# Kernel tuning notes

Measured on AMD Instinct MI355X. Metric: run time of the kernel, lower is better.

## Reference

```python
import jax, jax.numpy as jnp
from jax import lax
import numpy as np

D_MODEL = 1024
BATCH = 32
SEQ = 256
DEPTH = 2
DEC_BATCH = 4
DEC_SEQ = 1024
PAST_LEN = 256

GRID_W = 64
NA_HEADS = 8
NA_HEAD_DIM = 64
NA_WIDTH = NA_HEADS * NA_HEAD_DIM
NA_WIN_ROWS = 8
NA_WIN_COLS = 16
SSD_HEADS = 16
SSD_HEAD_DIM = 64
SSD_D_INNER = SSD_HEADS * SSD_HEAD_DIM
SSD_GROUPS = 2
SSD_STATE = 128
SSD_CONV = 5
SSD_XBC = SSD_D_INNER + 2 * SSD_GROUPS * SSD_STATE
RET_HEADS = 4
RET_QK_DIM = 256
RET_V_DIM = 512
RET_QK_W = RET_HEADS * RET_QK_DIM
RET_V_W = RET_HEADS * RET_V_DIM
SCAN_CHUNK = 64
FFN_HIDDEN = ((8 * D_MODEL + 3 * 256 - 1) // (3 * 256)) * 256
ROPE_BASE = 10000.0
EPS = 1e-6
L0_SPLITS = (NA_WIDTH, 2 * NA_WIDTH, 3 * NA_WIDTH, 3 * NA_WIDTH + SSD_D_INNER,
             3 * NA_WIDTH + SSD_D_INNER + SSD_XBC)
L0_IN = 3 * NA_WIDTH + SSD_D_INNER + SSD_XBC + 2 * SSD_HEADS
L0_MIX = NA_WIDTH + SSD_D_INNER
L1_SPLITS = (RET_QK_W, 2 * RET_QK_W, 2 * RET_QK_W + RET_V_W)
L1_IN = 2 * RET_QK_W + 2 * RET_V_W


F32 = jnp.float32


def rmsnorm(x, w):
    x32 = x.astype(F32)
    y = x32 * lax.rsqrt(jnp.mean(x32 * x32, axis=-1, keepdims=True) + EPS)
    return (y * w.astype(F32)).astype(x.dtype)


def adaln(cond, mod_w, mod_b):
    mod = jax.nn.silu(cond) @ mod_w + mod_b
    if mod.ndim == 2:
        mod = mod[:, None, :]
    return jnp.split(mod, 6, axis=-1)


def swiglu(h, w1, w3, w2):
    return (jax.nn.silu(h @ w1) * (h @ w3)) @ w2


def axial_rope(x):
    l, dh = x.shape[1], x.shape[-1]
    t = jnp.arange(l)
    row = (t // GRID_W).astype(F32)
    col = (t % GRID_W).astype(F32)
    half = dh // 2
    freqs = ROPE_BASE ** (-jnp.arange(0, half, 2, dtype=F32) / half)
    ang = jnp.concatenate([row[:, None] * freqs, col[:, None] * freqs], axis=-1)
    cos, sin = jnp.cos(ang)[:, None, :], jnp.sin(ang)[:, None, :]
    xr = x.astype(F32).reshape(x.shape[:-1] + (dh // 2, 2))
    x1, x2 = xr[..., 0], xr[..., 1]
    out = jnp.stack([x1 * cos - x2 * sin, x1 * sin + x2 * cos], axis=-1)
    return out.reshape(x.shape).astype(x.dtype)


def chunked_scan(q, k, v, log_a, s0):
    b, l, h, dk = q.shape
    dv = v.shape[-1]
    nc = l // SCAN_CHUNK

    def to_chunks(t):
        return jnp.moveaxis(t.astype(F32).reshape((b, nc, SCAN_CHUNK) + t.shape[2:]), 1, 0)

    lower = jnp.tril(jnp.ones((SCAN_CHUNK, SCAN_CHUNK), bool))[None, :, :, None]

    def step(s, inp):
        qi, ki, vi, ai = inp
        cs = jnp.cumsum(ai, axis=1)
        diff = cs[:, :, None, :] - cs[:, None, :, :]
        decay = jnp.exp(jnp.where(lower, diff, -jnp.inf))
        scores = jnp.einsum('bihd,bjhd->bijh', qi, ki) * decay
        y = jnp.einsum('bijh,bjhe->bihe', scores, vi)
        y = y + jnp.einsum('bihd,bhde->bihe', qi * jnp.exp(cs)[..., None], s)
        tail = jnp.exp(cs[:, -1:, :] - cs)
        s_new = (jnp.exp(cs[:, -1, :])[:, :, None, None] * s
                 + jnp.einsum('bjhd,bjhe->bhde', ki * tail[..., None], vi))
        return s_new, y

    s_fin, ys = lax.scan(step, s0.astype(F32), (to_chunks(q), to_chunks(k), to_chunks(v), to_chunks(log_a)))
    return jnp.moveaxis(ys, 0, 1).reshape(b, l, h, dv), s_fin


def bidir_scan(q, k, v_f, v_b, a_f, a_b, s0):
    flip = lambda t: jnp.flip(t, axis=1)
    y_f, s_f = chunked_scan(q, k, v_f, a_f, s0[:, 0])
    y_b, s_b = chunked_scan(flip(q), flip(k), flip(v_b), flip(a_b), s0[:, 1])
    return y_f + flip(y_b), jnp.stack([s_f, s_b], axis=1)


def depthwise_conv(x, w, b):
    pad = SSD_CONV // 2
    out = lax.conv_general_dilated(x, w[:, None, :].astype(x.dtype), window_strides=(1,),
                                   padding=[(pad, pad)], dimension_numbers=('NWC', 'WIO', 'NWC'),
                                   feature_group_count=x.shape[-1])
    return out + b


def ssd_mixer(z, xbc, dt_raw, conv_w, conv_b, a_log, dt_bias, d_skip, norm_w, s0):
    b, l, _ = z.shape
    xbc = jax.nn.silu(depthwise_conv(xbc, conv_w, conv_b)).astype(F32)
    xs, bs, cs = jnp.split(xbc, (SSD_D_INNER, SSD_D_INNER + SSD_GROUPS * SSD_STATE), axis=-1)
    rep = SSD_HEADS // SSD_GROUPS
    xh = xs.reshape(b, l, SSD_HEADS, SSD_HEAD_DIM)
    bh = jnp.repeat(bs.reshape(b, l, SSD_GROUPS, SSD_STATE), rep, axis=2)
    ch = jnp.repeat(cs.reshape(b, l, SSD_GROUPS, SSD_STATE), rep, axis=2)
    dt = jax.nn.softplus(dt_raw.astype(F32) + dt_bias.astype(F32))
    log_a = dt * (-jnp.exp(a_log.astype(F32)))
    y, s_fin = bidir_scan(ch, bh, xh * dt[:, :, 0, :, None], xh * dt[:, :, 1, :, None],
                          log_a[:, :, 0], log_a[:, :, 1], s0)
    y = y + d_skip.astype(F32)[:, None] * xh
    y = y.reshape(b, l, SSD_D_INNER) * jax.nn.silu(z.astype(F32))
    yg = y.reshape(b, l, SSD_GROUPS, SSD_D_INNER // SSD_GROUPS)
    yg = yg * lax.rsqrt(jnp.mean(yg * yg, axis=-1, keepdims=True) + EPS)
    return yg.reshape(b, l, SSD_D_INNER) * norm_w.astype(F32), s_fin


def na_context(q, k, v):
    s = jnp.einsum('blhd,bmhd->bhlm', q, k).astype(F32) * NA_HEAD_DIM ** -0.5
    p = jax.nn.softmax(s, axis=-1).astype(v.dtype)
    return jnp.einsum('bhlm,bmhd->blhd', p, v)


def na_latent(q, k, v, k_ctx, v_ctx, rel_bias):
    b, l, h, d = q.shape
    rows = l // GRID_W
    wr = min(NA_WIN_ROWS, rows)
    r = jnp.arange(rows)
    r0 = jnp.clip(r - wr // 2, 0, rows - wr)
    band_rows = r0[:, None] + jnp.arange(wr)
    kg = k.reshape(b, rows, GRID_W, h, d)[:, band_rows]
    vg = v.reshape(b, rows, GRID_W, h, d)[:, band_rows]
    qg = q.reshape(b, rows, GRID_W, h, d)
    scale = NA_HEAD_DIM ** -0.5
    s_loc = jnp.einsum('brchd,brswhd->bhrcsw', qg, kg).astype(F32) * scale
    col = jnp.arange(GRID_W)
    c0 = jnp.clip(col - NA_WIN_COLS // 2, 0, GRID_W - NA_WIN_COLS)
    col_in = (col[None, :] >= c0[:, None]) & (col[None, :] < c0[:, None] + NA_WIN_COLS)
    dr_idx = band_rows - r[:, None] + NA_WIN_ROWS - 1
    dc_idx = jnp.clip(col[None, :] - col[:, None] + NA_WIN_COLS - 1, 0, 2 * NA_WIN_COLS - 2)
    bias = rel_bias.astype(F32)[:, dr_idx[:, None, :, None], dc_idx[None, :, None, :]]
    s_loc = jnp.where(col_in[:, None, :], s_loc + bias[None], -jnp.inf)
    s_ctx = jnp.einsum('brchd,bmhd->bhrcm', qg, k_ctx).astype(F32) * scale
    n_loc = wr * GRID_W
    s_all = jnp.concatenate([s_loc.reshape(b, h, rows, GRID_W, n_loc), s_ctx], axis=-1)
    p = jax.nn.softmax(s_all, axis=-1).astype(v.dtype)
    p_loc = p[..., :n_loc].reshape(b, h, rows, GRID_W, wr, GRID_W)
    out = (jnp.einsum('bhrcsw,brswhd->brchd', p_loc, vg)
           + jnp.einsum('bhrcm,bmhd->brchd', p[..., n_loc:], v_ctx))
    return out.reshape(b, l, h, d)


def even_mixer(h, w_in, w_out, na_bias, conv_w, conv_b, a_log, dt_bias, d_skip, norm_w, cache):
    b, l, _ = h.shape
    q, k, v, z, xbc, dt_raw = jnp.split(h @ w_in, L0_SPLITS, axis=-1)
    heads = lambda t: t.reshape(b, l, NA_HEADS, NA_HEAD_DIM)
    q, k, v = heads(q), heads(k), heads(v)
    if cache is None:
        att = na_context(q, k, v)
        s0 = jnp.zeros((b, 2, SSD_HEADS, SSD_STATE, SSD_HEAD_DIM), F32)
    else:
        k_ctx, v_ctx, s0 = cache
        att = na_latent(q, k, v, k_ctx, v_ctx, na_bias)
    ssd, s_fin = ssd_mixer(z, xbc, dt_raw.reshape(b, l, 2, SSD_HEADS), conv_w, conv_b,
                           a_log, dt_bias, d_skip, norm_w, s0)
    mixed = jnp.concatenate([att.reshape(b, l, NA_WIDTH), ssd.astype(h.dtype)], axis=-1)
    return mixed @ w_out, (k, v, s_fin)


def odd_mixer(h, w_in, w_out, ret_decay, ret_norm_w, cache):
    b, l, _ = h.shape
    q, k, v, g = jnp.split(h @ w_in, L1_SPLITS, axis=-1)
    q = q.reshape(b, l, RET_HEADS, RET_QK_DIM)
    k = k.reshape(b, l, RET_HEADS, RET_QK_DIM) * RET_QK_DIM ** -0.5
    v = v.reshape(b, l, RET_HEADS, RET_V_DIM)
    if cache is None:
        s0 = jnp.zeros((b, 2, RET_HEADS, RET_QK_DIM, RET_V_DIM), F32)
    else:
        q, k, s0 = axial_rope(q), axial_rope(k), cache
    log_g = jax.nn.log_sigmoid(ret_decay.astype(F32))
    a_f = jnp.broadcast_to(log_g[0], (b, l, RET_HEADS))
    a_b = jnp.broadcast_to(log_g[1], (b, l, RET_HEADS))
    y, s_fin = bidir_scan(q, k, v, v, a_f, a_b, s0)
    y = y * lax.rsqrt(jnp.mean(y * y, axis=-1, keepdims=True) + EPS)
    y = y.reshape(b, l, RET_V_W) * ret_norm_w.astype(F32) * jax.nn.silu(g.astype(F32))
    return y.astype(h.dtype) @ w_out, s_fin


def block(x, cond, mixer, norm1_w, norm2_w, mod_w, mod_b, w1, w3, w2):
    sh1, sc1, g1, sh2, sc2, g2 = adaln(cond, mod_w, mod_b)
    out, aux = mixer(rmsnorm(x, norm1_w) * (1 + sc1) + sh1)
    x = x + g1 * out
    x = x + g2 * swiglu(rmsnorm(x, norm2_w) * (1 + sc2) + sh2, w1, w3, w2)
    return x, aux


def setup_inputs(seed: int = 0) -> dict:
    key = jax.random.key(seed)
    ks = iter(jax.random.split(key, 64))
    D = D_MODEL
    nrm = lambda shape, scale: jax.random.normal(next(ks), shape, F32) * scale
    uni = lambda shape, lo, hi: jax.random.uniform(next(ks), shape, F32, lo, hi)
    inp = {}
    inp['x_prompt'] = nrm((BATCH, SEQ, D), 1.0)
    inp['x_sample'] = nrm((DEC_BATCH, DEC_SEQ, D), 1.0)
    inp['cache_l0_na_k'] = nrm((DEC_BATCH, PAST_LEN, NA_HEADS, NA_HEAD_DIM), 1.0)
    inp['cache_l0_na_v'] = nrm((DEC_BATCH, PAST_LEN, NA_HEADS, NA_HEAD_DIM), 1.0)
    inp['state_l0_ssd'] = nrm((DEC_BATCH, 2, SSD_HEADS, SSD_STATE, SSD_HEAD_DIM), 0.1)
    inp['state_l1_ret'] = nrm((DEC_BATCH, 2, RET_HEADS, RET_QK_DIM, RET_V_DIM), 0.1)
    inp['c'] = nrm((DEC_BATCH, D), 1.0)
    inp['c_ctx'] = nrm((D,), 1.0)
    inp['l0_norm1_w'] = 1.0 + nrm((D,), 0.02)
    inp['l0_norm2_w'] = 1.0 + nrm((D,), 0.02)
    inp['l0_mod_w'] = nrm((D, 6 * D), 0.5 * D ** -0.5)
# ... rest of the reference not shown
```

## Files before the change

kernel.hip:

```cpp
#include <hip/hip_runtime.h>
#include <hip/hip_cooperative_groups.h>
#include <cstdio>
#include <cstdint>
namespace cg = cooperative_groups;

#ifndef N_SPLIT
#define N_SPLIT 0
#endif

#define LAS __attribute__((address_space(3)))
typedef unsigned short bf16_t;
typedef short bf16x8 __attribute__((ext_vector_type(8)));
typedef float f32x4 __attribute__((ext_vector_type(4)));
typedef unsigned u32x4 __attribute__((ext_vector_type(4)));
typedef unsigned u32x2 __attribute__((ext_vector_type(2)));

constexpr int T = 12288, TC = 8192, DM = 1024;
constexpr int NTHR = 512;
constexpr int LDS_BYTES = 163840;
constexpr int LDS_XB_OFF = LDS_BYTES - 16;
constexpr int FFN = 2816;

constexpr size_t al256(size_t x) { return (x + 255) & ~(size_t)255; }
constexpr size_t O_CTL   = 0;
// ... 23 lines not shown
constexpr size_t O_HID   = O_MIX + (size_t)T * 1536 * 2;
constexpr size_t O_QR    = O_HID + (size_t)T * 2816 * 2;
constexpr size_t O_KR    = O_QR + (size_t)T * 1024 * 2;
constexpr size_t O_KRT   = O_KR + (size_t)T * 1024 * 2;
constexpr size_t O_VRT   = O_KRT + (size_t)T * 1024 * 2;
constexpr size_t O_GR    = O_VRT + (size_t)T * 2048 * 2;
constexpr size_t O_YR    = O_GR + (size_t)T * 2048 * 2;
constexpr size_t O_RG    = O_YR + (size_t)2 * T * 2048 * 2;
constexpr size_t O_GP    = O_RG + (size_t)T * 2048 * 2;
constexpr size_t WS_END  = O_GP + (size_t)192 * 4 * 16 * 256 * 4;

constexpr size_t OUT_Y = 0, OUT_K = (size_t)T * 1024, OUT_V = OUT_K + (size_t)TC * 512, OUT_SSD = OUT_V + (size_t)TC * 512,
                 OUT_RET = OUT_SSD + (size_t)32 * 2 * 16 * 128 * 64;

struct Params { const float* in[36]; float* out; unsigned char* ws; int ph_lo, ph_hi; };

typedef float f32x2 __attribute__((ext_vector_type(2)));
typedef __bf16 nbf16x2 __attribute__((ext_vector_type(2)));
__device__ __forceinline__ unsigned cvt_pk_bf16(float lo, float hi) { const f32x2 v = {lo, hi}; const nbf16x2 b = __builtin_convertvector(v, nbf16x2); return __builtin_bit_cast(unsigned, b); }
__device__ __forceinline__ bf16_t f2bf(float x) { return (bf16_t)(cvt_pk_bf16(x, 0.f) & 0xffffu); }
__device__ __forceinline__ float bf_lo(unsigned w) { return __uint_as_float(w << 16); }
__device__ __forceinline__ float bf_hi(unsigned w) { return __uint_as_float(w & 0xffff0000u); }
__device__ __forceinline__ float bf2f(bf16_t b) { return __uint_as_float((unsigned)b << 16); }
__device__ __forceinline__ LAS unsigned char* opq(LAS unsigned char* p) { asm volatile("" : "+v"(p)); return p; }
__device__ __forceinline__ void unpack8(u32x4 w, float (&x)[8]) { x[0] = bf_lo(w.x); x[1] = bf_hi(w.x); x[2] = bf_lo(w.y); x[3] = bf_hi(w.y); x[4] = bf_lo(w.z); x[5] = bf_hi(w.z); x[6] = bf_lo(w.w); x[7] = bf_hi(w.w); }
__device__ __forceinline__ float siluf(float x) { return x * __builtin_amdgcn_rcpf(1.f + __expf(-x)); }
__device__ __forceinline__ float softplusf(float x) { return x > 20.f ? x : log1pf(__expf(x)); }
__device__ __forceinline__ bf16x8 as_bf16x8(u32x4 v) { return __builtin_bit_cast(bf16x8, v); }
__device__ __forceinline__ f32x4 mfma16(bf16x8 a, bf16x8 b, f32x4 c) { return __builtin_amdgcn_mfma_f32_16x16x32_bf16(a, b, c, 0, 0, 0); }
__device__ __forceinline__ float wave_sum(float v) {
#pragma unroll
    for (int o = 32; o >= 1; o >>= 1) v += __shfl_xor(v, o);
    return v;
}

constexpr int BM = 256, BK = 64, HALF = 128, HTB = HALF * BK * 2;
__device__ __forceinline__ int lds_byte(int r, int c) { const int st = (r >> 4) * 2 + (c >> 5), rr = r & 15, cc = c & 31, ob = rr * 64 + cc * 2; return st * 1024 + (ob ^ (((ob >> 9) & 1) << 5)); }
__device__ __forceinline__ void stage_rc(int b, int& R, int& C) { const int st = b / 1024, sb = b % 1024, swz = sb ^ (((sb >> 9) & 1) << 5); R = (st >> 1) * 16 + swz / 64; C = (st & 1) * 32 + (swz % 64) / 2; }

__device__ __forceinline__ bool tile_of(int L, int nM, int nN, int& pm, int& pn) {
    const int nwg = nM * nN; if (L >= nwg) return false;
    int wgid = L; { const int q = nwg / 8, r = nwg % 8, xcd = wgid % 8, off = wgid / 8; wgid = (xcd < r ? xcd * (q + 1) : r * (q + 1) + (xcd - r) * q) + off; }
    const int nig = 8 * nN, gid = wgid / nig, fm = gid * 8, gsz = (nM - fm) < 8 ? (nM - fm) : 8;
    pm = fm + ((wgid % nig) % gsz); pn = (wgid % nig) / gsz; return true;
}

template <class Epi>
__device__ __forceinline__ void gemm_tile(LAS unsigned char* lds, const bf16_t* __restrict__ A, const bf16_t* __restrict__ Bt, const int K, const int brow, const int bcol, const Epi& epi) {
    const int tid = threadIdx.x, wid = __builtin_amdgcn_readfirstlane(tid >> 6), lane = tid & 63, wr = wid >> 2, wc = wid & 3, fr = lane & 15, fq = lane >> 4;
    unsigned voff[2], voffB[2];
#pragma unroll
    for (int i = 0; i < 2; ++i) { int R, C; stage_rc(tid * 16 + i * 8192, R, C); voff[i] = (unsigned)(R * K + C) * 2u;
        const int rho = R & 31, Rb = (R & ~31) + 8 * ((rho & 15) >> 2) + 4 * (rho >> 4) + (rho & 3); voffB[i] = (unsigned)(Rb * K + C) * 2u; }
    const unsigned ldsw = (unsigned)wid * 1024u;
    const int aoff = lds_byte(wr * 64 + fr, fq * 8), boff = lds_byte(wc * 32 + fr, fq * 8);
    const char* cA = (const char*)(A + (size_t)brow * K); const char* cB = (const char*)(Bt + (size_t)bcol * K);
    const size_t kstep = (size_t)BK * 2, hstep = (size_t)HALF * K * 2;
#define SA(b, h) (((b) * 2 + (h)) * HTB)
#define SB(b, h) ((4 + (b) * 2 + (h)) * HTB)
#define STAGE(bufoff, gbase) do { _Pragma("unroll") for (int _i = 0; _i < 2; ++_i) \
        __builtin_amdgcn_global_load_lds((const unsigned*)((gbase) + ((bufoff) >= 4 * HTB ? voffB[_i] : voff[_i])), (LAS unsigned*)(lds + (bufoff) + ldsw + _i * 8192), 16, 0, 0); } while (0)
#define LDA(dst, b, h) do { _Pragma("unroll") for (int m = 0; m < 4; ++m) _Pragma("unroll") for (int k = 0; k < 2; ++k) dst[m][k] = *(const LAS bf16x8*)(lds + SA(b, h) + aoff + m * 2048 + k * 1024); } while (0)
#define LDB(dst, b, h) do { _Pragma("unroll") for (int n = 0; n < 2; ++n) _Pragma("unroll") for (int k = 0; k < 2; ++k) dst[n][k] = *(const LAS bf16x8*)(lds + SB(b, h) + boff + n * 2048 + k * 1024); } while (0)
#define MMA(ai, bj, At, Bt_) do { __builtin_amdgcn_s_setprio(1); _Pragma("unroll") for (int m = 0; m < 4; ++m) _Pragma("unroll") for (int n = 0; n < 2; ++n) _Pragma("unroll") for (int k = 0; k < 2; ++k) \
        acc[ai][bj][m][n] = __builtin_amdgcn_mfma_f32_16x16x32_bf16(Bt_[n][k], At[m][k], acc[ai][bj][m][n], 0, 0, 0); __builtin_amdgcn_s_setprio(0); } while (0)
#define WAIT_V(n) asm volatile("s_waitcnt vmcnt(" #n ")" ::: "memory")
#define WAIT_L(n) asm volatile("s_waitcnt lgkmcnt(" #n ")" ::: "memory")
#define BAR __builtin_amdgcn_s_barrier()
#define SCHED __builtin_amdgcn_sched_barrier(0)
    f32x4 acc[2][2][4][2];
#pragma unroll
    for (int a = 0; a < 2; ++a)
#pragma unroll
        for (int b = 0; b < 2; ++b)
#pragma unroll
            for (int m = 0; m < 4; ++m)
#pragma unroll
                for (int n = 0; n < 2; ++n) acc[a][b][m][n] = (f32x4){0.f, 0.f, 0.f, 0.f};
    bf16x8 At[4][2], B0[2][2], B1[2][2];
    const int nt = K / BK;
    STAGE(SB(0, 0), cB); STAGE(SA(0, 0), cA); STAGE(SB(0, 1), cB + hstep); STAGE(SA(0, 1), cA + hstep);
    if (wr == 1) BAR;
    WAIT_V(4); BAR;
    STAGE(SB(1, 0), cB + kstep); STAGE(SA(1, 0), cA + kstep); STAGE(SB(1, 1), cB + hstep + kstep);
    WAIT_V(6); BAR;
    for (int t = 0; t < nt - 2; t += 2) {
        const char* a1 = cA + (size_t)(t + 1) * kstep; const char* a2 = cA + (size_t)(t + 2) * kstep; const char* b2 = cB + (size_t)(t + 2) * kstep;
        const char* a3 = a2 + kstep; const char* b3 = b2 + kstep;
        LDB(B0, 0, 0); SCHED; LDA(At, 0, 0); STAGE(SA(1, 1), a1 + hstep);
        WAIT_L(8); BAR; WAIT_L(0); MMA(0, 0, At, B0); BAR; SCHED;
        LDB(B1, 0, 1); STAGE(SB(0, 0), b2);
        BAR; WAIT_L(0); MMA(0, 1, At, B1); BAR;
        LDA(At, 0, 1); STAGE(SA(0, 0), a2);
        BAR; WAIT_L(0); MMA(1, 0, At, B0); BAR; SCHED;
        STAGE(SB(0, 1), b2 + hstep);
        WAIT_V(6); BAR; MMA(1, 1, At, B1); BAR;
        LDB(B0, 1, 0); SCHED; LDA(At, 1, 0); STAGE(SA(0, 1), a2 + hstep);
        WAIT_L(8); BAR; WAIT_L(0); MMA(0, 0, At, B0); BAR; SCHED;
        LDB(B1, 1, 1); STAGE(SB(1, 0), b3);
        BAR; WAIT_L(0); MMA(0, 1, At, B1); BAR;
        LDA(At, 1, 1); STAGE(SA(1, 0), a3);
        BAR; WAIT_L(0); MMA(1, 0, At, B0); BAR; SCHED;
        STAGE(SB(1, 1), b3 + hstep);
        WAIT_V(6); BAR; MMA(1, 1, At, B1); BAR;
    }
    { const char* a1 = cA + (size_t)(nt - 1) * kstep;
      LDB(B0, 0, 0); LDA(At, 0, 0); STAGE(SA(1, 1), a1 + hstep);
      BAR; WAIT_L(0); MMA(0, 0, At, B0); BAR;
      LDB(B1, 0, 1); BAR; WAIT_L(0); MMA(0, 1, At, B1); BAR;
      LDA(At, 0, 1); WAIT_V(4); BAR; WAIT_L(0); MMA(1, 0, At, B0); MMA(1, 1, At, B1); BAR; }
    { LDB(B0, 1, 0); LDA(At, 1, 0); WAIT_V(2); BAR; WAIT_L(0); MMA(0, 0, At, B0); BAR;
      LDB(B1, 1, 1); WAIT_V(0); BAR; WAIT_L(0); MMA(0, 1, At, B1); BAR;
      LDA(At, 1, 1); BAR; WAIT_L(0); MMA(1, 0, At, B0); MMA(1, 1, At, B1); BAR; }
    if (wr == 0) BAR;
    epi(acc, brow, bcol, wr, wc, fr, fq);
    WAIT_V(0);
    __syncthreads();
#undef SA
#undef SB
#undef STAGE
#undef LDA
#undef LDB
#undef MMA
#undef WAIT_V
#undef WAIT_L
#undef BAR
#undef SCHED
}

template <class F>
__device__ __forceinline__ void epi_each(const f32x4 (&acc)[2][2][4][2], int brow, int bcol, int wr, int wc, int fr, int fq, F f) {
#pragma unroll
    for (int ai = 0; ai < 2; ++ai)
#pragma unroll
        for (int m = 0; m < 4; ++m)
#pragma unroll
            for (int bj = 0; bj < 2; ++bj) f(brow + ai * 128 + wr * 64 + m * 16 + fr, bcol + bj * 128 + wc * 32 + fq * 8, acc[ai][bj][m][0], acc[ai][bj][m][1]);
}
__device__ __forceinline__ void st_bf16x4(bf16_t* p, f32x4 v) { u32x2 w; w.x = cvt_pk_bf16(v[0], v[1]); w.y = cvt_pk_bf16(v[2], v[3]); *(u32x2*)p = w; }
__device__ __forceinline__ void st_bf16x8(bf16_t* p, f32x4 a, f32x4 b) { u32x4 w; w.x = cvt_pk_bf16(a[0], a[1]); w.y = cvt_pk_bf16(a[2], a[3]); w.z = cvt_pk_bf16(b[0], b[1]); w.w = cvt_pk_bf16(b[2], b[3]); *(u32x4*)p = w; }
__device__ __forceinline__ void st_bf16_T(bf16_t* base, size_t col, int row, f32x4 v) {
#pragma unroll
    for (int j = 0; j < 4; ++j) base[(col + j) * (size_t)T + row] = f2bf(v[j]);
}

struct EpiIn0 {
    bf16_t *Q0, *K0, *V0T, *Z, *XBC; float *DT, *outK, *outV;
    __device__ __forceinline__ void operator()(const f32x4 (&acc)[2][2][4][2], int brow, int bcol, int wr, int wc, int fr, int fq) const {
        if (bcol < 512) epi_each(acc, brow, bcol, wr, wc, fr, fq, [&](int r, int c, f32x4 v, f32x4 w) { st_bf16x8(Q0 + (size_t)r * 512 + c, v * 0.125f, w * 0.125f); });
        else if (bcol < 1024) epi_each(acc, brow, bcol, wr, wc, fr, fq, [&](int r, int c, f32x4 v, f32x4 w) { c -= 512; st_bf16x8(K0 + (size_t)r * 512 + c, v, w);
// ... 45 lines not shown
        const float x1 = v[2 * q], x2 = v[2 * q + 1];
        o[2 * q] = x1 * cs - x2 * sn; o[2 * q + 1] = x1 * sn + x2 * cs;
    }
    return o;
}
struct EpiIn1 {
    bf16_t *QR, *KR, *KRT, *VRT, *GR;
    __device__ __forceinline__ void operator()(const f32x4 (&acc)[2][2][4][2], int brow, int bcol, int wr, int wc, int fr, int fq) const {
        const bool lat = brow >= TC;
        if (bcol < 1024) epi_each(acc, brow, bcol, wr, wc, fr, fq, [&](int r, int c, f32x4 v, f32x4 w) { if (lat) { v = rope4(v, r, c); w = rope4(w, r, c + 4); } st_bf16x8(QR + (size_t)r * 1024 + c, v, w); });
        else if (bcol < 2048) epi_each(acc, brow, bcol, wr, wc, fr, fq, [&](int r, int c, f32x4 v, f32x4 w) { c -= 1024; v = v * 0.0625f; w = w * 0.0625f; if (lat) { v = rope4(v, r, c); w = rope4(w, r, c + 4); }
            st_bf16x8(KR + (size_t)r * 1024 + c, v, w); st_bf16_T(KRT, c, r, v); st_bf16_T(KRT, c + 4, r, w); });
        else if (bcol < 4096) epi_each(acc, brow, bcol, wr, wc, fr, fq, [&](int r, int c, f32x4 v, f32x4 w) { st_bf16_T(VRT, c - 2048, r, v); st_bf16_T(VRT, c - 2048 + 4, r, w); });
        else epi_each(acc, brow, bcol, wr, wc, fr, fq, [&](int r, int c, f32x4 v, f32x4 w) { st_bf16x8(GR + (size_t)r * 2048 + (c - 4096), v, w); });
    }
};

__device__ __forceinline__ void prep_phase(const Params& p, LAS unsigned char* lds, const int part, const int bx, const int G);
template <class Epi>
__device__ __forceinline__ void gemm_phase(LAS unsigned char* lds, const bf16_t* A, const bf16_t* Bt, int N, int K, const Epi& epi, const Params* pp = nullptr, int idle_part = 0) {
    const int nM = T / BM, nN = N / BM;
    if (idle_part && (int)blockIdx.x >= nM * nN) { prep_phase(*pp, lds, idle_part, (int)blockIdx.x - nM * nN, (int)gridDim.x - nM * nN); return; }
    for (int i = 0;; ++i) { int pm, pn; if (!tile_of(i * (int)gridDim.x + (int)blockIdx.x, nM, nN, pm, pn)) break; gemm_tile(lds, A, Bt, K, pm * BM, pn * BM, epi); }
}

__device__ __forceinline__ void transpose_tile(LAS unsigned char* lds, const float* __restrict__ src, int N, int k0, int n0, bf16_t* __restrict__ dst, int drow0, int ldd) {
    LAS float* tl = (LAS float*)lds; const int tid = threadIdx.x;
#pragma unroll
    for (int i = 0; i < 2; ++i) { const int r = (tid >> 4) + 32 * i, c = (tid & 15) * 4;
        f32x4 v = (f32x4){0.f, 0.f, 0.f, 0.f}; if (n0 + c < N) v = *(const f32x4*)(src + (size_t)(k0 + r) * N + n0 + c);
        tl[r * 65 + c] = v[0]; tl[r * 65 + c + 1] = v[1]; tl[r * 65 + c + 2] = v[2]; tl[r * 65 + c + 3] = v[3]; }
    __syncthreads();
    { const int n = tid >> 3, kg = (tid & 7) * 8; float x[8];
#pragma unroll
      for (int e = 0; e < 8; ++e) x[e] = tl[(kg + e) * 65 + n];
      u32x4 w; w.x = cvt_pk_bf16(x[0], x[1]); w.y = cvt_pk_bf16(x[2], x[3]); w.z = cvt_pk_bf16(x[4], x[5]); w.w = cvt_pk_bf16(x[6], x[7]);
      *(u32x4*)(dst + (size_t)(drow0 + n) * ldd + k0 + kg) = w; }
    __syncthreads();
}
struct TJob { const float* src; bf16_t* dst; int K, N, Npad, mode; };
__device__ __forceinline__ void prep_phase(const Params& p, LAS unsigned char* lds, const int part, const int bx, const int G) {
    unsigned char* ws = p.ws; const int tid = threadIdx.x;
    const int mod_lo = part == 0 ? 0 : 96, mod_hi = part == 0 ? 96 : (part == 1 ? 192 : 96), job_lo = part == 0 ? 0 : 5, job_hi = part == 0 ? 5 : (part == 2 ? 10 : 5);
    float* MOD = (float*)(ws + O_MOD);
    if (mod_lo + bx < mod_hi) {
        LAS float* sc = (LAS float*)lds;
// ... 135 lines not shown
            for (int j = 0; j < 4; ++j) { const int kc = ch.kc0 + 16 * t + 4 * fq + j; const bool ok = kc >= c0 && kc < c0 + 16; const int dc = min(max(kc - qc + 15, 0), 30);
                s[t][j] = ok ? s[t][j] + ch.biasrow[dc] : -INFINITY; }
    }
    float mx = fmaxf(fmaxf(fmaxf(s[0][0], s[0][1]), fmaxf(s[0][2], s[0][3])), fmaxf(fmaxf(s[1][0], s[1][1]), fmaxf(s[1][2], s[1][3])));
    mx = fmaxf(mx, __shfl_xor(mx, 16)); mx = fmaxf(mx, __shfl_xor(mx, 32));
    const float mn = fmaxf(st.m, mx), alpha = __expf(st.m - mn); st.m = mn;
    float ps = 0.f;
#pragma unroll
    for (int t = 0; t < 2; ++t)
#pragma unroll
        for (int j = 0; j < 4; ++j) { s[t][j] = __expf(s[t][j] - mn); ps += s[t][j]; }
    st.l = st.l * alpha + ps;
    u32x4 pw; pw.x = cvt_pk_bf16(s[0][0], s[0][1]); pw.y = cvt_pk_bf16(s[0][2], s[0][3]); pw.z = cvt_pk_bf16(s[1][0], s[1][1]); pw.w = cvt_pk_bf16(s[1][2], s[1][3]);
    const bf16x8 pf = as_bf16x8(pw);
#pragma unroll
    for (int dt = 0; dt < 4; ++dt) st.o[dt] = mfma16(as_bf16x8(vw[dt]), pf, st.o[dt] * alpha);
}
__device__ __forceinline__ void na_phase(const Params& p, LAS unsigned char* lds) {
    unsigned char* ws = p.ws; const bf16_t* Q0 = (const bf16_t*)(ws + O_Q0); const bf16_t* K0 = (const bf16_t*)(ws + O_K0); const bf16_t* V0T = (const bf16_t*)(ws + O_V0T);
    const bf16_t* CK = (const bf16_t*)(ws + O_CK); const bf16_t* CVT = (const bf16_t*)(ws + O_CVT); bf16_t* MIX = (bf16_t*)(ws + O_MIX); const float* nb = p.in[14];
    const int lane = threadIdx.x & 63, fr = lane & 15, fq = lane >> 4, gw = blockIdx.x * 8 + (threadIdx.x >> 6), nwv = gridDim.x * 8;
    LAS float* lnb = (LAS float*)(lds + 20480);
    for (int u = threadIdx.x; u < 8 * 465; u += NTHR) lnb[u] = nb[u];
    constexpr int WOFF = 40960, WRS = 2064;
    const bool has_dt = (int)blockIdx.x * 8 + 7 >= 1024 && (int)blockIdx.x * 8 - 1024 < T / 16;
    if (has_dt) { const bf16_t* W = (const bf16_t*)(ws + O_W0IN) + (size_t)4096 * 1024;
#pragma unroll
        for (int q = 0; q < 8; ++q) { const int pid = q * NTHR + threadIdx.x, row = pid >> 7, c8 = pid & 127; *(LAS u32x4*)(lds + WOFF + row * WRS + c8 * 16) = *(const u32x4*)(W + (size_t)row * 1024 + c8 * 8); } }
    __syncthreads();
    { const bf16_t* H = (const bf16_t*)(ws + O_H); float* DT = (float*)(ws + O_DT);
      LAS unsigned char* const wb = opq(lds + WOFF + fr * WRS + fq * 16);
      for (int it = gw - 1024; it >= 0 && it < T / 16; it += nwv) {
          f32x4 d0 = (f32x4){0.f, 0.f, 0.f, 0.f}, d1 = d0;
#pragma unroll
          for (int kb = 0; kb < 4; ++kb) {
              bf16x8 hf[8]; __builtin_amdgcn_sched_barrier(0);
#pragma unroll
              for (int ks = 0; ks < 8; ++ks) hf[ks] = *(const bf16x8*)(H + (size_t)(it * 16 + fr) * 1024 + (kb * 8 + ks) * 32 + fq * 8);
#pragma unroll
              for (int ks = 0; ks < 8; ++ks) { const int k = kb * 8 + ks;
                  const bf16x8 w0 = *(const LAS bf16x8*)(wb + k * 64), w1 = *(const LAS bf16x8*)(wb + 16 * WRS + k * 64);
                  d0 = mfma16(w0, hf[ks], d0); d1 = mfma16(w1, hf[ks], d1); } }
          *(f32x4*)(DT + (size_t)(it * 16 + fr) * 32 + 4 * fq) = d0; *(f32x4*)(DT + (size_t)(it * 16 + fr) * 32 + 16 + 4 * fq) = d1; } }
    const int bx = blockIdx.x, wv = threadIdx.x >> 6;
    for (int k = 0; k < 2; ++k) {
        int it;
        if (gridDim.x != 256) { it = gw * 2 + k; if (gw * 2 + k >= 3072) break; if (gw >= 512 && k == 0) { } it = (gw < 1024) ? (k ? -1 : gw) : 1024 + 2 * (gw - 1024) + k; if (it < 0) break; }
        else if (bx < 128) { if (k) break; const int q = (bx >> 3) * 8 + wv; it = ((q >> 5) << 8) | ((bx & 7) << 5) | (q & 31); }
        else { const int j = bx - 128, x = j & 7, idx = (j >> 3) * 16 + wv * 2 + k; it = 1024 + (((4 * x + (idx >> 6)) << 6) | (idx & 63)); }
        if (it >= 1024 + 2048) break;
        NaState st[2];
#pragma unroll
        for (int u = 0; u < 2; ++u) { st[u].m = -INFINITY; st[u].l = 0.f;
#pragma unroll
            for (int d = 0; d < 4; ++d) st[u].o[d] = (f32x4){0.f, 0.f, 0.f, 0.f}; }
        bf16x8 qf[2][2]; int qtok0, h, b, r = 0, qc0 = 0, NC = 8; const bool lat = it < 1024;
        if (lat) { b = it >> 8; h = (it >> 5) & 7; r = (it >> 1) & 15; qc0 = (it & 1) * 32; qtok0 = TC + b * 1024 + r * 64 + qc0 + fr; NC = 24; }
        else { const int u = it - 1024; b = u >> 6; h = (u >> 3) & 7; qtok0 = b * 256 + (u & 7) * 32 + fr; }
        const int r0 = min(max(r - 4, 0), 8);
#pragma unroll
        for (int u = 0; u < 2; ++u)
#pragma unroll
            for (int ks = 0; ks < 2; ++ks) qf[u][ks] = *(const bf16x8*)(Q0 + (size_t)(qtok0 + 16 * u) * 512 + h * 64 + ks * 32 + fq * 8);
        auto get = [&](int c) { NaChunk ch; ch.biasrow = lnb; ch.kc0 = 0; ch.local = false; ch.tile = -1;
            if (!lat) { const int ktok = b * 256 + c * 32; ch.kb = K0 + (size_t)ktok * 512 + h * 64; ch.vtb = V0T + (size_t)(h * 64) * T + ktok; ch.ldv = T; }
// ... 2 lines not shown
                const int l = c - 8, s_ = l >> 1, u = l & 1, br = r0 + s_, ct = qc0 + 16 * u, kc0 = min(min(max(ct - 8, 0), 48), 32), ktok = TC + b * 1024 + br * 64 + kc0;
                ch.kb = K0 + (size_t)ktok * 512 + h * 64; ch.vtb = V0T + (size_t)(h * 64) * T + ktok; ch.ldv = T; ch.biasrow = lnb + h * 465 + (br - r + 7) * 31; ch.kc0 = kc0; ch.local = true; ch.tile = u; }
            return ch; };
        bf16x8 kfa[2][2], kfb[2][2], kfc[2][2]; u32x4 vwa[4], vwb[4], vwc[4];
        { const NaChunk c0_ = get(0), c1_ = get(1); na_load(c0_, fr, fq, kfa, vwa); na_load(c1_, fr, fq, kfb, vwb); }
        auto step = [&](const bf16x8 (&kfx)[2][2], const u32x4 (&vwx)[4], bf16x8 (&kfy)[2][2], u32x4 (&vwy)[4], int c) {
            if (c + 2 < NC) { const NaChunk n2 = get(c + 2); na_load(n2, fr, fq, kfy, vwy); }
            const NaChunk cur = get(c);
            if (cur.tile != 1) na_compute(st[0], qf[0], kfx, vwx, cur, fq, qc0 + fr);
            if (cur.tile != 0) na_compute(st[1], qf[1], kfx, vwx, cur, fq, qc0 + 16 + fr);
        };
        for (int c = 0; c < NC; c += 3) {
            step(kfa, vwa, kfc, vwc, c);
            if (c + 1 < NC) step(kfb, vwb, kfa, vwa, c + 1);
            if (c + 2 < NC) step(kfc, vwc, kfb, vwb, c + 2);
        }
#pragma unroll
        for (int u = 0; u < 2; ++u) { float l = st[u].l; l += __shfl_xor(l, 16); l += __shfl_xor(l, 32); const float inv = 1.f / l;
#pragma unroll
            for (int dt = 0; dt < 4; ++dt) st_bf16x4(MIX + (size_t)(qtok0 + 16 * u) * 1536 + h * 64 + dt * 16 + 4 * fq, st[u].o[dt] * inv); }
    }
}

template <int DK, bool SSD, int DV, bool GPRE>
__device__ __forceinline__ void scan_item(LAS unsigned char* lds, const bf16_t* Qg, const bf16_t* Kg, int ldqk, const bf16_t* KTg, const bf16_t* VTg, int tok0, int nch, int dir,
                          const float* s0, float* sfin, int ldS, bf16_t* Y, int ldy, const float* DTp, float dtb, float aneg, const float* GPh  ) {
    constexpr int NKS = DK / 32, RS = DK * 2 + 16, TS = 144, NPT = DV / 16, NPW = NPT / 2  , NPI = NPT / 4  ;
    constexpr int OQ = 1024, OK_ = OQ + 64 * RS, OKT = GPRE ? OK_ : OK_ + 64 * RS, OVT = OKT + DK * TS, OS = OVT + DV * TS;
    static_assert(OS + DV * RS <= LDS_XB_OFF, "scan LDS budget");
    constexpr int NPQ = 64 * DK / 8 / NTHR, NPKT = DK * 8 / NTHR, NPV = DV * 8 / NTHR, C8 = DK / 8, NPK = GPRE ? 0 : NPQ;
    LAS float* le = (LAS float*)lds; LAS float* ldtv = le + 64; LAS float* ldtt = le + 128; LAS float* lE = le + 192;
    const int tid = threadIdx.x, wid = __builtin_amdgcn_readfirstlane(tid >> 6), lane = tid & 63, fr = lane & 15, fq = lane >> 4;
    const int it = wid & 3, ph = wid >> 2, i = it * 16 + fr;
    constexpr int RPQ = NTHR / C8;
    LAS unsigned char* const qb = opq(lds + OQ + i * RS + fq * 16);
    LAS unsigned char* const kb_ = opq(lds + OK_ + fr * RS + fq * 16);
    LAS unsigned char* const zb = opq(lds + OS + (NPW * ph * 16 + fr) * RS + fq * 16);
    LAS unsigned char* const ktb = opq(lds + OKT + (ph * NKS * 16 + fr) * TS + fq * 16);
    LAS unsigned char* const vyb = opq(lds + OVT + (NPW * ph * 16 + fr) * TS + fq * 8);
    LAS unsigned char* const vsb = opq(lds + OVT + (it * 16 + fr) * TS + fq * 16);
    LAS unsigned char* const stb = opq(lds + OS + (it * 16 + 4 * fq) * RS + (ph * NKS * 16 + fr) * 2);
    LAS unsigned char* const cqb = opq(lds + OQ + (tid / C8) * RS + (tid % C8) * 16);
    LAS unsigned char* const ckb = opq(lds + OK_ + (tid / C8) * RS + (tid % C8) * 16);
    LAS unsigned char* const cktb = opq(lds + OKT + (tid >> 3) * TS + (tid & 7) * 16);
    LAS unsigned char* const cvb = opq(lds + OVT + (tid >> 3) * TS + (tid & 7) * 16);
    u32x4 pf[NPQ + NPK + NPKT + NPV]; f32x4 gcur[4];
// ... 334 lines not shown
    (void)xcd_barrier_post((unsigned*)(p.ws + O_CTL) + 256, (volatile LAS unsigned*)(lds + LDS_XB_OFF));
    unsigned char* ws = p.ws;
    float* MOD = (float*)(ws + O_MOD); bf16_t* H = (bf16_t*)(ws + O_H); float* XA = (float*)(ws + O_XA);
#ifdef ONLY_PHASE
#define PH_ON(k) ((k) == ONLY_PHASE)
#else
#define PH_ON(k) (p.ph_lo <= (k) && (k) < p.ph_hi)
#endif
#ifndef PROBE_MASK
#define PROBE_MASK 0
#endif
#define PH_BEGIN(k) if (PH_ON(k)) { for (int rep = 0; rep <= ((PROBE_MASK >> (k)) & 1); ++rep) {
#define PH_END(k) } } if (p.ph_lo <= (k) && (k) + 1 < p.ph_hi) { if ((k) == 0 && p.ph_lo < 0) grid.sync(); else { XcdBarrier xb_; xb_.bar = (unsigned*)(p.ws + O_CTL) + 256; xb_.x = xb_xcc_id(); xb_.st = (volatile LAS unsigned*)(lds + LDS_XB_OFF); xcd_barrier(xb_); } }
    PH_BEGIN(0) prep_phase(p, lds, 0, (int)blockIdx.x, (int)gridDim.x);
        if (gridDim.x <= 192) { prep_phase(p, lds, 1, (int)blockIdx.x, (int)gridDim.x); prep_phase(p, lds, 2, (int)blockIdx.x, (int)gridDim.x); } PH_END(0)
    PH_BEGIN(1) norm_phase(p.in[0], p.in[1], p.in[8], MOD, 0, 1024, H, nullptr); PH_END(1)
    PH_BEGIN(2) EpiIn0 e{(bf16_t*)(ws + O_Q0), (bf16_t*)(ws + O_K0), (bf16_t*)(ws + O_V0T), (bf16_t*)(ws + O_Z), (bf16_t*)(ws + O_XBC), (float*)(ws + O_DT), p.out + OUT_K, p.out + OUT_V};
        gemm_phase(lds, H, (const bf16_t*)(ws + O_W0IN), 4096, 1024, e); PH_END(2)
    PH_BEGIN(3) conv_phase(p, lds); na_phase(p, lds); PH_END(3)
    PH_BEGIN(4) ssd_phase(p, lds, rep); PH_END(4)
    PH_BEGIN(5) ssd_gate_phase(p); PH_END(5)
    PH_BEGIN(6) EpiRes e{p.in[0], p.in[1], XA, MOD + 2048}; gemm_phase(lds, (const bf16_t*)(ws + O_MIX), (const bf16_t*)(ws + O_W0OUT), 1024, 1536, e, &p, gridDim.x > 192 ? 1 : 0); PH_END(6)
    PH_BEGIN(7) norm_phase(XA, XA + (size_t)TC * 1024, p.in[9], MOD, 3072, 4096, H, nullptr); PH_END(7)
    PH_BEGIN(8) EpiSwiglu e{(bf16_t*)(ws + O_HID)}; gemm_phase(lds, H, (const bf16_t*)(ws + O_W0UP), 5632, 1024, e); PH_END(8)
    PH_BEGIN(9) EpiRes e{XA, XA + (size_t)TC * 1024, XA, MOD + 5120}; gemm_phase(lds, (const bf16_t*)(ws + O_HID), (const bf16_t*)(ws + O_W0DN), 1024, 2816, e, &p, gridDim.x > 192 ? 2 : 0); PH_END(9)
    PH_BEGIN(10) norm_phase(XA, XA + (size_t)TC * 1024, p.in[24], MOD + 5 * 6144, 0, 1024, H, nullptr); PH_END(10)
    PH_BEGIN(11) EpiIn1 e{(bf16_t*)(ws + O_QR), (bf16_t*)(ws + O_KR), (bf16_t*)(ws + O_KRT), (bf16_t*)(ws + O_VRT), (bf16_t*)(ws + O_GR)};
        in1_phase(p, lds, e);
        if (gridDim.x != 256) { XcdBarrier xb_; xb_.bar = (unsigned*)(p.ws + O_CTL) + 256; xb_.x = xb_xcc_id(); xb_.st = (volatile LAS unsigned*)(lds + LDS_XB_OFF); xcd_barrier(xb_); retg_phase(p); } PH_END(11)
    PH_BEGIN(12) ret_phase(p, lds, rep); PH_END(12)
    PH_BEGIN(13) ret_gate_phase(p); PH_END(13)
    PH_BEGIN(14) EpiRes e{XA, XA + (size_t)TC * 1024, XA, MOD + 5 * 6144 + 2048}; gemm_phase(lds, (const bf16_t*)(ws + O_RG), (const bf16_t*)(ws + O_W1OUT), 1024, 2048, e); PH_END(14)
    PH_BEGIN(15) norm_phase(XA, XA + (size_t)TC * 1024, p.in[25], MOD + 5 * 6144, 3072, 4096, H, nullptr); PH_END(15)
    PH_BEGIN(16) EpiSwiglu e{(bf16_t*)(ws + O_HID)}; gemm_phase(lds, H, (const bf16_t*)(ws + O_W1UP), 5632, 1024, e); PH_END(16)
    PH_BEGIN(17) EpiRes e{XA, XA + (size_t)TC * 1024, XA, MOD + 5 * 6144 + 5120}; gemm_phase(lds, (const bf16_t*)(ws + O_HID), (const bf16_t*)(ws + O_W1DN), 1024, 2816, e); PH_END(17)
    PH_BEGIN(18) norm_phase(XA, XA + (size_t)TC * 1024, p.in[35], nullptr, 0, 0, nullptr, p.out + OUT_Y); PH_END(18)
}

extern "C" void kernel_launch(void* const* d_in, const int* in_sizes, int n_in, void* d_out, int out_size, void* d_ws, size_t ws_size, hipStream_t stream) {
    static int grid_blocks = 0;
    if (grid_blocks == 0) {
        if (n_in != 36 || ws_size < WS_END) { fprintf(stderr, "kernel_launch: unexpected n_in %d / ws %zu (need %zu)\n", n_in, ws_size, (size_t)WS_END); grid_blocks = -1; return; }
        int dev = 0, cus = 0, per_cu = 0;
        hipGetDevice(&dev); hipDeviceGetAttribute(&cus, hipDeviceAttributeMultiprocessorCount, dev);
        if (hipFuncSetAttribute((const void*)fwd_megakernel, hipFuncAttributeMaxDynamicSharedMemorySize, LDS_BYTES) != hipSuccess) { fprintf(stderr, "kernel_launch: hipFuncSetAttribute failed\n"); grid_blocks = -1; return; }
        if (hipOccupancyMaxActiveBlocksPerMultiprocessor(&per_cu, (const void*)fwd_megakernel, NTHR, LDS_BYTES) != hipSuccess || per_cu < 1) { fprintf(stderr, "kernel_launch: occupancy query failed (%d)\n", per_cu); grid_blocks = -1; return; }
        grid_blocks = cus * per_cu;
    }
    if (grid_blocks < 0) return;
    hipMemsetAsync((char*)d_ws + O_CTL, 0, 16384, stream);
    Params p{};
    for (int i = 0; i < 36; ++i) p.in[i] = (const float*)d_in[i];
    p.out = (float*)d_out; p.ws = (unsigned char*)d_ws;
#if N_SPLIT
    for (int ph = 0; ph < N_PHASES; ++ph) { p.ph_lo = ph; p.ph_hi = ph + 1; void* args[] = {&p};
        hipError_t e = hipLaunchCooperativeKernel((void*)fwd_megakernel, dim3(grid_blocks), dim3(NTHR), args, LDS_BYTES, stream);
        if (e != hipSuccess) { fprintf(stderr, "launch failed: %s\n", hipGetErrorString(e)); break; } }
#else
    p.ph_lo = 0; p.ph_hi = N_PHASES; void* args[] = {&p};
    hipError_t e = hipLaunchCooperativeKernel((void*)fwd_megakernel, dim3(grid_blocks), dim3(NTHR), args, LDS_BYTES, stream);
    if (e != hipSuccess) fprintf(stderr, "cooperative launch failed: %s (grid %d)\n", hipGetErrorString(e), grid_blocks);
#endif
}
```

Before: 1.490 ms.

## Overlap last FFN up-projection column tile with down-projection via per-row flags

```diff
diff --git a/kernel.hip b/kernel.hip
--- a/kernel.hip
+++ b/kernel.hip
@@ -69,7 +69,6 @@
 __device__ __forceinline__ float bf_lo(unsigned w) { return __uint_as_float(w << 16); }
 __device__ __forceinline__ float bf_hi(unsigned w) { return __uint_as_float(w & 0xffff0000u); }
 __device__ __forceinline__ float bf2f(bf16_t b) { return __uint_as_float((unsigned)b << 16); }
-__device__ __forceinline__ LAS unsigned char* opq(LAS unsigned char* p) { asm volatile("" : "+v"(p)); return p; }
 __device__ __forceinline__ void unpack8(u32x4 w, float (&x)[8]) { x[0] = bf_lo(w.x); x[1] = bf_hi(w.x); x[2] = bf_lo(w.y); x[3] = bf_hi(w.y); x[4] = bf_lo(w.z); x[5] = bf_hi(w.z); x[6] = bf_lo(w.w); x[7] = bf_hi(w.w); }
 __device__ __forceinline__ float siluf(float x) { return x * __builtin_amdgcn_rcpf(1.f + __expf(-x)); }
 __device__ __forceinline__ float softplusf(float x) { return x > 20.f ? x : log1pf(__expf(x)); }
@@ -92,8 +91,7 @@
     pm = fm + ((wgid % nig) % gsz); pn = (wgid % nig) / gsz; return true;
 }
 
-template <class Epi>
-__device__ __forceinline__ void gemm_tile(LAS unsigned char* lds, const bf16_t* __restrict__ A, const bf16_t* __restrict__ Bt, const int K, const int brow, const int bcol, const Epi& epi) {
+__device__ __forceinline__ void gemm_core(LAS unsigned char* lds, const bf16_t* __restrict__ A, const bf16_t* __restrict__ Bt, const int K, const int brow, const int bcol, const int k0, const int klen, f32x4 (&acc)[2][2][4][2]) {
     const int tid = threadIdx.x, wid = __builtin_amdgcn_readfirstlane(tid >> 6), lane = tid & 63, wr = wid >> 2, wc = wid & 3, fr = lane & 15, fq = lane >> 4;
     unsigned voff[2], voffB[2];
 #pragma unroll
@@ -101,7 +99,7 @@
         const int rho = R & 31, Rb = (R & ~31) + 8 * ((rho & 15) >> 2) + 4 * (rho >> 4) + (rho & 3); voffB[i] = (unsigned)(Rb * K + C) * 2u; }
     const unsigned ldsw = (unsigned)wid * 1024u;
     const int aoff = lds_byte(wr * 64 + fr, fq * 8), boff = lds_byte(wc * 32 + fr, fq * 8);
-    const char* cA = (const char*)(A + (size_t)brow * K); const char* cB = (const char*)(Bt + (size_t)bcol * K);
+    const char* cA = (const char*)(A + (size_t)brow * K + k0); const char* cB = (const char*)(Bt + (size_t)bcol * K + k0);
     const size_t kstep = (size_t)BK * 2, hstep = (size_t)HALF * K * 2;
 #define SA(b, h) (((b) * 2 + (h)) * HTB)
 #define SB(b, h) ((4 + (b) * 2 + (h)) * HTB)
@@ -115,17 +113,8 @@
 #define WAIT_L(n) asm volatile("s_waitcnt lgkmcnt(" #n ")" ::: "memory")
 #define BAR __builtin_amdgcn_s_barrier()
 #define SCHED __builtin_amdgcn_sched_barrier(0)
-    f32x4 acc[2][2][4][2];
-#pragma unroll
-    for (int a = 0; a < 2; ++a)
-#pragma unroll
-        for (int b = 0; b < 2; ++b)
-#pragma unroll
-            for (int m = 0; m < 4; ++m)
-#pragma unroll
-                for (int n = 0; n < 2; ++n) acc[a][b][m][n] = (f32x4){0.f, 0.f, 0.f, 0.f};
     bf16x8 At[4][2], B0[2][2], B1[2][2];
-    const int nt = K / BK;
+    const int nt = klen / BK;
     STAGE(SB(0, 0), cB); STAGE(SA(0, 0), cA); STAGE(SB(0, 1), cB + hstep); STAGE(SA(0, 1), cA + hstep);
     if (wr == 1) BAR;
     WAIT_V(4); BAR;
@@ -160,9 +149,6 @@
       LDB(B1, 1, 1); WAIT_V(0); BAR; WAIT_L(0); MMA(0, 1, At, B1); BAR;
       LDA(At, 1, 1); BAR; WAIT_L(0); MMA(1, 0, At, B0); MMA(1, 1, At, B1); BAR; }
     if (wr == 0) BAR;
-    epi(acc, brow, bcol, wr, wc, fr, fq);
-    WAIT_V(0);
-    __syncthreads();
 #undef SA
 #undef SB
 #undef STAGE
@@ -173,6 +159,25 @@
 #undef WAIT_L
 #undef BAR
 #undef SCHED
+}
+__device__ __forceinline__ void acc_zero(f32x4 (&acc)[2][2][4][2]) {
+#pragma unroll
+    for (int a = 0; a < 2; ++a)
+#pragma unroll
+        for (int b = 0; b < 2; ++b)
+#pragma unroll
+            for (int m = 0; m < 4; ++m)
+#pragma unroll
+                for (int n = 0; n < 2; ++n) acc[a][b][m][n] = (f32x4){0.f, 0.f, 0.f, 0.f};
+}
+template <class Epi>
+__device__ __forceinline__ void gemm_tile(LAS unsigned char* lds, const bf16_t* __restrict__ A, const bf16_t* __restrict__ Bt, const int K, const int brow, const int bcol, const Epi& epi) {
+    const int tid = threadIdx.x, wid = __builtin_amdgcn_readfirstlane(tid >> 6), lane = tid & 63, wr = wid >> 2, wc = wid & 3, fr = lane & 15, fq = lane >> 4;
+    f32x4 acc[2][2][4][2]; acc_zero(acc);
+    gemm_core(lds, A, Bt, K, brow, bcol, 0, K, acc);
+    epi(acc, brow, bcol, wr, wc, fr, fq);
+    asm volatile("s_waitcnt vmcnt(0)" ::: "memory");
+    __syncthreads();
 }
 
 template <class F>
@@ -264,6 +269,30 @@
     const int nM = T / BM, nN = N / BM;
     if (idle_part && (int)blockIdx.x >= nM * nN) { prep_phase(*pp, lds, idle_part, (int)blockIdx.x - nM * nN, (int)gridDim.x - nM * nN); return; }
     for (int i = 0;; ++i) { int pm, pn; if (!tile_of(i * (int)gridDim.x + (int)blockIdx.x, nM, nN, pm, pn)) break; gemm_tile(lds, A, Bt, K, pm * BM, pn * BM, epi); }
+}
+
+__device__ __forceinline__ void down_phase(const Params& p, LAS unsigned char* lds, const bf16_t* Hn, const bf16_t* Wup, const bf16_t* Wdn, const EpiRes& er, unsigned* flags, int idle_part) {
+    unsigned char* ws = p.ws; bf16_t* HID = (bf16_t*)(ws + O_HID);
+    const int bx = (int)blockIdx.x, tid = threadIdx.x;
+    if (bx < 192) {
+        int pm, pn; tile_of(bx, T / BM, 4, pm, pn);
+        const int wid = __builtin_amdgcn_readfirstlane(tid >> 6), lane = tid & 63, wr = wid >> 2, wc = wid & 3, fr = lane & 15, fq = lane >> 4;
+        f32x4 acc[2][2][4][2]; acc_zero(acc);
+        gemm_core(lds, HID, Wdn, FFN, pm * BM, pn * BM, 0, 2560, acc);
+        if (tid == 0) { unsigned sp = 0; while (__hip_atomic_load(flags + pm, __ATOMIC_RELAXED, __HIP_MEMORY_SCOPE_AGENT) == 0u && ++sp < (1u << 22)) __builtin_amdgcn_s_sleep(2);
+            __builtin_amdgcn_fence(__ATOMIC_ACQUIRE, "agent"); asm volatile("s_waitcnt vmcnt(0)" ::: "memory"); }
+        __syncthreads();
+        gemm_core(lds, HID, Wdn, FFN, pm * BM, pn * BM, 2560, 256, acc);
+        er(acc, pm * BM, pn * BM, wr, wc, fr, fq);
+        asm volatile("s_waitcnt vmcnt(0)" ::: "memory");
+        __syncthreads();
+    } else {
+        const int i = bx - 192;
+        if (i < 48) { const EpiSwiglu es{HID}; gemm_tile(lds, Hn, Wup, 1024, i * BM, 21 * BM, es);
+            if (tid == 0) { __builtin_amdgcn_fence(__ATOMIC_RELEASE, "agent"); asm volatile("s_waitcnt vmcnt(0)" ::: "memory");
+                __hip_atomic_store(flags + i, 1u, __ATOMIC_RELAXED, __HIP_MEMORY_SCOPE_AGENT); } }
+        if (idle_part) prep_phase(p, lds, idle_part, i, (int)gridDim.x - 192);
+    }
 }
 
 __device__ __forceinline__ void transpose_tile(LAS unsigned char* lds, const float* __restrict__ src, int N, int k0, int n0, bf16_t* __restrict__ dst, int drow0, int ldd) {
@@ -445,25 +474,14 @@
     const int lane = threadIdx.x & 63, fr = lane & 15, fq = lane >> 4, gw = blockIdx.x * 8 + (threadIdx.x >> 6), nwv = gridDim.x * 8;
     LAS float* lnb = (LAS float*)(lds + 20480);
     for (int u = threadIdx.x; u < 8 * 465; u += NTHR) lnb[u] = nb[u];
-    constexpr int WOFF = 40960, WRS = 2064;
-    const bool has_dt = (int)blockIdx.x * 8 + 7 >= 1024 && (int)blockIdx.x * 8 - 1024 < T / 16;
-    if (has_dt) { const bf16_t* W = (const bf16_t*)(ws + O_W0IN) + (size_t)4096 * 1024;
-#pragma unroll
-        for (int q = 0; q < 8; ++q) { const int pid = q * NTHR + threadIdx.x, row = pid >> 7, c8 = pid & 127; *(LAS u32x4*)(lds + WOFF + row * WRS + c8 * 16) = *(const u32x4*)(W + (size_t)row * 1024 + c8 * 8); } }
     __syncthreads();
-    { const bf16_t* H = (const bf16_t*)(ws + O_H); float* DT = (float*)(ws + O_DT);
-      LAS unsigned char* const wb = opq(lds + WOFF + fr * WRS + fq * 16);
+    { const bf16_t* H = (const bf16_t*)(ws + O_H); const bf16_t* W = (const bf16_t*)(ws + O_W0IN) + (size_t)4096 * 1024; float* DT = (float*)(ws + O_DT);
       for (int it = gw - 1024; it >= 0 && it < T / 16; it += nwv) {
           f32x4 d0 = (f32x4){0.f, 0.f, 0.f, 0.f}, d1 = d0;
-#pragma unroll
-          for (int kb = 0; kb < 4; ++kb) {
-              bf16x8 hf[8]; __builtin_amdgcn_sched_barrier(0);
-#pragma unroll
-              for (int ks = 0; ks < 8; ++ks) hf[ks] = *(const bf16x8*)(H + (size_t)(it * 16 + fr) * 1024 + (kb * 8 + ks) * 32 + fq * 8);
-#pragma unroll
-              for (int ks = 0; ks < 8; ++ks) { const int k = kb * 8 + ks;
-                  const bf16x8 w0 = *(const LAS bf16x8*)(wb + k * 64), w1 = *(const LAS bf16x8*)(wb + 16 * WRS + k * 64);
-                  d0 = mfma16(w0, hf[ks], d0); d1 = mfma16(w1, hf[ks], d1); } }
+#pragma unroll 8
+          for (int ks = 0; ks < 32; ++ks) { const bf16x8 hf = *(const bf16x8*)(H + (size_t)(it * 16 + fr) * 1024 + ks * 32 + fq * 8);
+              const bf16x8 w0 = *(const bf16x8*)(W + (size_t)fr * 1024 + ks * 32 + fq * 8), w1 = *(const bf16x8*)(W + (size_t)(16 + fr) * 1024 + ks * 32 + fq * 8);
+              d0 = mfma16(w0, hf, d0); d1 = mfma16(w1, hf, d1); }
           *(f32x4*)(DT + (size_t)(it * 16 + fr) * 32 + 4 * fq) = d0; *(f32x4*)(DT + (size_t)(it * 16 + fr) * 32 + 16 + 4 * fq) = d1; } }
     const int bx = blockIdx.x, wv = threadIdx.x >> 6;
     for (int k = 0; k < 2; ++k) {
@@ -512,6 +530,7 @@
     }
 }
 
+__device__ __forceinline__ LAS unsigned char* opq(LAS unsigned char* p) { asm volatile("" : "+v"(p)); return p; }
 template <int DK, bool SSD, int DV, bool GPRE>
 __device__ __forceinline__ void scan_item(LAS unsigned char* lds, const bf16_t* Qg, const bf16_t* Kg, int ldqk, const bf16_t* KTg, const bf16_t* VTg, int tok0, int nch, int dir,
                           const float* s0, float* sfin, int ldS, bf16_t* Y, int ldy, const float* DTp, float dtb, float aneg, const float* GPh  ) {
@@ -892,8 +911,8 @@
     PH_BEGIN(5) ssd_gate_phase(p); PH_END(5)
     PH_BEGIN(6) EpiRes e{p.in[0], p.in[1], XA, MOD + 2048}; gemm_phase(lds, (const bf16_t*)(ws + O_MIX), (const bf16_t*)(ws + O_W0OUT), 1024, 1536, e, &p, gridDim.x > 192 ? 1 : 0); PH_END(6)
     PH_BEGIN(7) norm_phase(XA, XA + (size_t)TC * 1024, p.in[9], MOD, 3072, 4096, H, nullptr); PH_END(7)
-    PH_BEGIN(8) EpiSwiglu e{(bf16_t*)(ws + O_HID)}; gemm_phase(lds, H, (const bf16_t*)(ws + O_W0UP), 5632, 1024, e); PH_END(8)
-    PH_BEGIN(9) EpiRes e{XA, XA + (size_t)TC * 1024, XA, MOD + 5120}; gemm_phase(lds, (const bf16_t*)(ws + O_HID), (const bf16_t*)(ws + O_W0DN), 1024, 2816, e, &p, gridDim.x > 192 ? 2 : 0); PH_END(9)
+    PH_BEGIN(8) EpiSwiglu e{(bf16_t*)(ws + O_HID)}; gemm_phase(lds, H, (const bf16_t*)(ws + O_W0UP), 5376, 1024, e); PH_END(8)
+    PH_BEGIN(9) EpiRes e{XA, XA + (size_t)TC * 1024, XA, MOD + 5120}; down_phase(p, lds, H, (const bf16_t*)(ws + O_W0UP), (const bf16_t*)(ws + O_W0DN), e, (unsigned*)(ws + O_CTL) + 3712, 2); PH_END(9)
     PH_BEGIN(10) norm_phase(XA, XA + (size_t)TC * 1024, p.in[24], MOD + 5 * 6144, 0, 1024, H, nullptr); PH_END(10)
     PH_BEGIN(11) EpiIn1 e{(bf16_t*)(ws + O_QR), (bf16_t*)(ws + O_KR), (bf16_t*)(ws + O_KRT), (bf16_t*)(ws + O_VRT), (bf16_t*)(ws + O_GR)};
         in1_phase(p, lds, e);
@@ -902,8 +921,8 @@
     PH_BEGIN(13) ret_gate_phase(p); PH_END(13)
     PH_BEGIN(14) EpiRes e{XA, XA + (size_t)TC * 1024, XA, MOD + 5 * 6144 + 2048}; gemm_phase(lds, (const bf16_t*)(ws + O_RG), (const bf16_t*)(ws + O_W1OUT), 1024, 2048, e); PH_END(14)
     PH_BEGIN(15) norm_phase(XA, XA + (size_t)TC * 1024, p.in[25], MOD + 5 * 6144, 3072, 4096, H, nullptr); PH_END(15)
-    PH_BEGIN(16) EpiSwiglu e{(bf16_t*)(ws + O_HID)}; gemm_phase(lds, H, (const bf16_t*)(ws + O_W1UP), 5632, 1024, e); PH_END(16)
-    PH_BEGIN(17) EpiRes e{XA, XA + (size_t)TC * 1024, XA, MOD + 5 * 6144 + 5120}; gemm_phase(lds, (const bf16_t*)(ws + O_HID), (const bf16_t*)(ws + O_W1DN), 1024, 2816, e); PH_END(17)
+    PH_BEGIN(16) EpiSwiglu e{(bf16_t*)(ws + O_HID)}; gemm_phase(lds, H, (const bf16_t*)(ws + O_W1UP), 5376, 1024, e); PH_END(16)
+    PH_BEGIN(17) EpiRes e{XA, XA + (size_t)TC * 1024, XA, MOD + 5 * 6144 + 5120}; down_phase(p, lds, H, (const bf16_t*)(ws + O_W1UP), (const bf16_t*)(ws + O_W1DN), e, (unsigned*)(ws + O_CTL) + 3712 + 64, 0); PH_END(17)
     PH_BEGIN(18) norm_phase(XA, XA + (size_t)TC * 1024, p.in[35], nullptr, 0, 0, nullptr, p.out + OUT_Y); PH_END(18)
 }
 
@@ -916,6 +935,7 @@
         if (hipFuncSetAttribute((const void*)fwd_megakernel, hipFuncAttributeMaxDynamicSharedMemorySize, LDS_BYTES) != hipSuccess) { fprintf(stderr, "kernel_launch: hipFuncSetAttribute failed\n"); grid_blocks = -1; return; }
         if (hipOccupancyMaxActiveBlocksPerMultiprocessor(&per_cu, (const void*)fwd_megakernel, NTHR, LDS_BYTES) != hipSuccess || per_cu < 1) { fprintf(stderr, "kernel_launch: occupancy query failed (%d)\n", per_cu); grid_blocks = -1; return; }
         grid_blocks = cus * per_cu;
+        if (grid_blocks != 256) { fprintf(stderr, "kernel_launch: built for 256 co-resident workgroups (MI355X: 256 CUs x 1), got %d\n", grid_blocks); grid_blocks = -1; return; }
     }
     if (grid_blocks < 0) return;
     hipMemsetAsync((char*)d_ws + O_CTL, 0, 16384, stream);
```

After: 1.482 ms. About the same (-0.5%).
